# Kernel tuning notes

Hardware: AMD Instinct MI355X
Metric: run time of the kernel (lower is better)

## Reference

```python
"""Hybrid streaming encoder trunk: one inference step for two request groups sharing weights.

Each of DEPTH layers:
  xn = RMSNorm(x)
  z  = xn @ W_in   (single combined projection; columns partitioned into
       [u_A | v_A | B | C | h | gate_A | gate_B])
  Mixer A (gMLP spatial gating, 128-position chunks, GMLP_GROUPS head groups):
       u, v = GELU(u_A), LayerNorm(GELU(v_A));  a = u * (tril(W_s[g]) v + b_s[g])
  Mixer B (short gated convolution): bconv = B * causal_depthwise_conv3(C * h)
  merge: m = sigmoid(gate_A) * (a @ W_pA) + sigmoid(gate_B) * (bconv @ W_pB)
  x = x + m @ W_o
  x = x + SwiGLU(RMSNorm(x))
Final RMSNorm.

Inputs:
  x_prompt   (BATCH, SEQ, D_MODEL)         first SEQ frames of new streams (positions 0..SEQ-1)
  x_sample   (DEC_BATCH, DEC_SEQ, D_MODEL) next frames of running streams (positions PAST_LEN..)
  state_conv (DEPTH, DEC_BATCH, CONV_WIDTH-1, WIDTH_B)  last 2 conv-input rows (C*h) per layer
  weights (see setup_inputs)
Outputs (tuple):
  y_prompt          (BATCH, SEQ, D_MODEL)
  y_sample          (DEC_BATCH, DEC_SEQ, D_MODEL)
  new_conv_prompt   (DEPTH, BATCH, CONV_WIDTH-1, WIDTH_B)       conv state left by the prompt group
  new_conv_sample   (DEPTH, DEC_BATCH, CONV_WIDTH-1, WIDTH_B)   updated conv state of the sample group
  new_gmlp_v_sample (DEPTH, DEC_BATCH, DEC_SEQ, WIDTH_A)        v rows of the new (partial) gMLP chunk
"""
import jax, jax.numpy as jnp
from jax import lax
import numpy as np

D_MODEL = 1024
BATCH = 32
SEQ = 2048
DEPTH = 4
DEC_BATCH = 32
DEC_SEQ = 32

GMLP_CHUNK = 128
GMLP_GROUPS = 8
WIDTH_A = D_MODEL
GMLP_HEAD = WIDTH_A // GMLP_GROUPS
WIDTH_B = D_MODEL
CONV_WIDTH = 3
D_FF = ((8 * D_MODEL // 3 + 255) // 256) * 256
EPS = 1e-6
SPLITS = (WIDTH_A, WIDTH_A, WIDTH_B, WIDTH_B, WIDTH_B, D_MODEL, D_MODEL)
IN_COLS = sum(SPLITS)
SPLIT_IDX = tuple(int(i) for i in np.cumsum(SPLITS)[:-1])


def rmsnorm(x, g):
    xf = x.astype(jnp.float32)
    r = lax.rsqrt(jnp.mean(xf * xf, axis=-1, keepdims=True) + EPS)
    return (xf * r).astype(x.dtype) * g


def layernorm(x, g, b):
    xf = x.astype(jnp.float32)
    mu = jnp.mean(xf, axis=-1, keepdims=True)
    var = jnp.mean(jnp.square(xf - mu), axis=-1, keepdims=True)
    return ((xf - mu) * lax.rsqrt(var + EPS)).astype(x.dtype) * g + b


def spatial_gate(v, w_s, b_s):
    """Causal per-group position mixing inside 128-position chunks.
    v: (B, L, WIDTH_A), chunks start at position 0 of v. w_s: (G, 128, 128), b_s: (G, 128)."""
    bsz, L, _ = v.shape
    n_chunks = -(-L // GMLP_CHUNK)
    pad = n_chunks * GMLP_CHUNK - L
    vp = jnp.pad(v, ((0, 0), (0, pad), (0, 0)))
    vr = vp.reshape(bsz, n_chunks, GMLP_CHUNK, GMLP_GROUPS, GMLP_HEAD)
    mask = jnp.tril(jnp.ones((GMLP_CHUNK, GMLP_CHUNK), dtype=bool))
    ws = jnp.where(mask[None], w_s, jnp.zeros_like(w_s))
    out = jnp.einsum('gij,bcjgd->bcigd', ws, vr) + b_s.T[None, None, :, :, None]
    return out.reshape(bsz, n_chunks * GMLP_CHUNK, WIDTH_A)[:, :L]


def mixer(xn, conv_prev, w_in, ln_g, ln_b, w_s, b_s, conv_w, w_pa, w_pb, w_o):
    """xn: (B, L, D); conv_prev: (B, 2, WIDTH_B). Returns (out, new conv rows, v rows)."""
    z = xn @ w_in
    u_a, v_a, bg, cg, hh, ga, gb = jnp.split(z, SPLIT_IDX, axis=-1)
    u = jax.nn.gelu(u_a, approximate=False)
    v = layernorm(jax.nn.gelu(v_a, approximate=False), ln_g, ln_b)
    a = u * spatial_gate(v, w_s, b_s)
    L = xn.shape[1]
    xc = jnp.concatenate([conv_prev, cg * hh], axis=1)
    conv = conv_w[0] * xc[:, :L] + conv_w[1] * xc[:, 1:L + 1] + conv_w[2] * xc[:, 2:]
    bconv = bg * conv
    m = jax.nn.sigmoid(ga) * (a @ w_pa) + jax.nn.sigmoid(gb) * (bconv @ w_pb)
    return m @ w_o, xc[:, -(CONV_WIDTH - 1):], v


def swiglu(x, w_gate, w_up, w_down):
    return (jax.nn.silu(x @ w_gate) * (x @ w_up)) @ w_down


def trunk(x, conv_states, norm_mix, w_in, ln_g, ln_b, w_s, b_s, conv_w,
          w_pa, w_pb, w_o, norm_ffn, w_gate, w_up, w_down, norm_final):
    new_conv, new_v = [], []
    for l in range(DEPTH):
        mo, c_new, v_rows = mixer(rmsnorm(x, norm_mix[l]), conv_states[l], w_in[l], ln_g[l], ln_b[l],
                                  w_s[l], b_s[l], conv_w[l], w_pa[l], w_pb[l], w_o[l])
        x = x + mo
        x = x + swiglu(rmsnorm(x, norm_ffn[l]), w_gate[l], w_up[l], w_down[l])
        new_conv.append(c_new)
        new_v.append(v_rows)
    return rmsnorm(x, norm_final), jnp.stack(new_conv), jnp.stack(new_v)


def setup_inputs(seed: int = 0) -> dict:
    key = jax.random.key(seed)
    ks = jax.random.split(key, 20)
    f32 = jnp.float32
    def nrm(k, shape, scale):
        return jax.random.normal(k, shape, f32) * scale
    return {
        "x_prompt": nrm(ks[0], (BATCH, SEQ, D_MODEL), 1.0),
        "x_sample": nrm(ks[1], (DEC_BATCH, DEC_SEQ, D_MODEL), 1.0),
        "state_conv": nrm(ks[2], (DEPTH, DEC_BATCH, CONV_WIDTH - 1, WIDTH_B), 1.0),
        "norm_mix": 1.0 + nrm(ks[3], (DEPTH, D_MODEL), 0.02),
        "w_in": nrm(ks[4], (DEPTH, D_MODEL, IN_COLS), D_MODEL ** -0.5),
        "gmlp_ln_g": 1.0 + nrm(ks[5], (DEPTH, WIDTH_A), 0.02),
        "gmlp_ln_b": nrm(ks[6], (DEPTH, WIDTH_A), 0.02),
        "w_s": nrm(ks[7], (DEPTH, GMLP_GROUPS, GMLP_CHUNK, GMLP_CHUNK), GMLP_CHUNK ** -0.5),
        "b_s": 1.0 + nrm(ks[8], (DEPTH, GMLP_GROUPS, GMLP_CHUNK), 0.02),
        "conv_w": nrm(ks[9], (DEPTH, CONV_WIDTH, WIDTH_B), CONV_WIDTH ** -0.5),
        "w_pa": nrm(ks[10], (DEPTH, WIDTH_A, D_MODEL), WIDTH_A ** -0.5),
        "w_pb": nrm(ks[11], (DEPTH, WIDTH_B, D_MODEL), WIDTH_B ** -0.5),
        "w_o": nrm(ks[12], (DEPTH, D_MODEL, D_MODEL), 0.5 * D_MODEL ** -0.5),
        "norm_ffn": 1.0 + nrm(ks[13], (DEPTH, D_MODEL), 0.02),
        "w_gate": nrm(ks[14], (DEPTH, D_MODEL, D_FF), D_MODEL ** -0.5),
        "w_up": nrm(ks[15], (DEPTH, D_MODEL, D_FF), D_MODEL ** -0.5),
        "w_down": nrm(ks[16], (DEPTH, D_FF, D_MODEL), 0.5 * D_FF ** -0.5),
        "norm_final": 1.0 + nrm(ks[17], (D_MODEL,), 0.02),
    }


def reference(x_prompt, x_sample, state_conv, norm_mix, w_in, gmlp_ln_g, gmlp_ln_b, w_s, b_s,
              conv_w, w_pa, w_pb, w_o, norm_ffn, w_gate, w_up, w_down, norm_final):
    params = (norm_mix, w_in, gmlp_ln_g, gmlp_ln_b, w_s, b_s, conv_w,
              w_pa, w_pb, w_o, norm_ffn, w_gate, w_up, w_down, norm_final)
    zero_conv = jnp.zeros((DEPTH, x_prompt.shape[0], CONV_WIDTH - 1, WIDTH_B), dtype=x_prompt.dtype)
    y_prompt, new_conv_prompt, _ = trunk(x_prompt, zero_conv, *params)
    y_sample, new_conv_sample, new_gmlp_v_sample = trunk(x_sample, state_conv, *params)
    return (y_prompt, y_sample, new_conv_prompt, new_conv_sample, new_gmlp_v_sample)
```

## Files before the change

kernel.hip:

```cpp
#include <hip/hip_runtime.h>
#include <hip/hip_cooperative_groups.h>
#include <cstdio>
#include <cstdint>
namespace cg = cooperative_groups;

#ifndef PHASE_MASK
#define PHASE_MASK 511
#endif
#ifndef PROBE_DUP
#define PROBE_DUP 0
#endif
#ifndef MK_MULTI
#define MK_MULTI 0
#endif

constexpr int MP = 65536, MS = 1024, MT = MP + MS, DM = 1024, NL = 4, DFF = 2816, NIN = 7168;
constexpr float EPS = 1e-6f;
constexpr size_t OUT_YS = (size_t)MP * DM, OUT_NCP = OUT_YS + (size_t)MS * DM, OUT_NCS = OUT_NCP + (size_t)NL * 32 * 2 * DM, OUT_V = OUT_NCS + (size_t)NL * 32 * 2 * DM;
constexpr size_t OUT_TOTAL = OUT_V + (size_t)NL * 32 * 32 * DM;

constexpr size_t MiB = (size_t)1 << 20;
constexpr size_t WS_SSQM = 0, WS_SSQF = 5 * MiB, WS_LNS = 10 * MiB;
constexpr size_t WS_CTL = 20 * MiB, CTL_BYTES = 16384;
constexpr size_t WS_W = 24 * MiB;
constexpr size_t LW_WIN = 0, LW_WPAB = LW_WIN + (size_t)NIN * DM * 2, LW_WO = LW_WPAB + (size_t)2048 * DM * 2, LW_WGU = LW_WO + (size_t)DM * DM * 2,
                 LW_WD = LW_WGU + (size_t)2 * DFF * DM * 2, LW_WSP = LW_WD + (size_t)DM * DFF * 2, LW_WSS = LW_WSP + (size_t)8 * 128 * 128 * 2, LW_BYTES = LW_WSS + (size_t)8 * 128 * 128 * 2;
constexpr size_t WS_XB = 176 * MiB;
constexpr size_t WS_AB = 306 * MiB;
constexpr size_t WS_GV = 566 * MiB;
constexpr size_t WS_CH = 696 * MiB;
constexpr size_t WS_END = 826 * MiB;
static_assert(WS_W + NL * LW_BYTES <= WS_XB, "weights overflow");

namespace pg8 {
#define PG8_LAS __attribute__((address_space(3)))
typedef unsigned short bf16_t;
typedef short bf16x8 __attribute__((ext_vector_type(8)));
typedef float f32x4 __attribute__((ext_vector_type(4)));
typedef float f32x2 __attribute__((ext_vector_type(2)));
typedef unsigned u32x4 __attribute__((ext_vector_type(4)));
typedef unsigned u32x2 __attribute__((ext_vector_type(2)));
constexpr int BM = 256, BK = 64, HALF = 128, HTB = HALF * BK * 2, STAGE_BYTES = 8 * HTB, NXCD = 8, WGM = 8;

__host__ __device__ __forceinline__ int lds_byte(int r, int c) { const int st = (r >> 4) * 2 + (c >> 5), rr = r & 15, cc = c & 31, ob = rr * 64 + cc * 2; return st * 1024 + (ob ^ (((ob >> 9) & 1) << 5)); }
__host__ __device__ __forceinline__ void stage_rc(int b, int& R, int& C) { const int st = b / 1024, sb = b % 1024, swz = sb ^ (((sb >> 9) & 1) << 5); R = (st >> 1) * 16 + swz / 64; C = (st & 1) * 32 + (swz % 64) / 2; }
__host__ __device__ __forceinline__ int perm32(int rho) { const int n = rho >> 4, i = rho & 15; return 8 * (i >> 2) + 4 * n + (i & 3); }

struct Unit { int pm, pn; };
struct Gemm { const bf16_t* A; const bf16_t* Bt; int M, N, K, lda, asplit_pn, asplit_off; };

struct StaticOrder {
    int nM, nN, nwg, G, c;
    __host__ __device__ void init(int M, int N, int G_, int c_) { nM = M / BM; nN = N / BM; nwg = nM * nN; G = G_; c = c_; }
    __host__ __device__ bool next(int i, Unit& u) const {
        const long L = (long)i * G + c; if (L >= nwg) return false;
        int wgid = (int)L; { const int q = nwg / NXCD, r = nwg % NXCD, xcd = wgid % NXCD, off = wgid / NXCD; wgid = (xcd < r ? xcd * (q + 1) : r * (q + 1) + (xcd - r) * q) + off; }
        const int nig = WGM * nN, gid = wgid / nig, fm = gid * WGM, gsz = (nM - fm) < WGM ? (nM - fm) : WGM;
        u.pm = fm + ((wgid % nig) % gsz); u.pn = (wgid % nig) / gsz; return true;
    }
    __device__ __forceinline__ void a_ready(const Unit&) const {}
    __device__ __forceinline__ void done(const Unit&) const {}
};

__device__ __forceinline__ unsigned cvt_pk_bf16(float lo, float hi) { unsigned r; asm volatile("v_cvt_pk_bf16_f32 %0, %1, %2" : "=v"(r) : "v"(lo), "v"(hi)); return r; }
__device__ __forceinline__ float bf_lo(unsigned w) { return __uint_as_float(w << 16); }
__device__ __forceinline__ float bf_hi(unsigned w) { return __uint_as_float(w & 0xffff0000u); }
__device__ __forceinline__ f32x2 gelu_pk(f32x2 v) {
    const f32x2 av = __builtin_elementwise_abs(v), d = av * 0.2316418882f + 1.0f;
    f32x2 t; t.x = __builtin_amdgcn_rcpf(d.x); t.y = __builtin_amdgcn_rcpf(d.y);
    f32x2 q = t * 0.5307027145f + (-0.7265760135f); q = q * t + 0.7107068705f; q = q * t + (-0.142248368f); q = q * t + 0.127414796f; q = q * t;
    const f32x2 s = (v * v) * (-0.72134752044f);
    f32x2 e; e.x = __builtin_amdgcn_exp2f(s.x); e.y = __builtin_amdgcn_exp2f(s.y);
    const f32x2 m = v * (q * e), r = v - m;
    f32x2 o; o.x = v.x < 0.f ? m.x : r.x; o.y = v.y < 0.f ? m.y : r.y; return o;
}
__device__ __forceinline__ f32x4 gelu4(f32x4 v) { const f32x2 a = gelu_pk((f32x2){v[0], v[1]}), b = gelu_pk((f32x2){v[2], v[3]}); return (f32x4){a.x, a.y, b.x, b.y}; }
__device__ __forceinline__ float sigmoidf_(float x) { return __builtin_amdgcn_rcpf(1.0f + __builtin_amdgcn_exp2f(x * -1.44269504f)); }
__device__ __forceinline__ f32x4 sigmoid4(f32x4 v) { return (f32x4){sigmoidf_(v[0]), sigmoidf_(v[1]), sigmoidf_(v[2]), sigmoidf_(v[3])}; }
__device__ __forceinline__ u32x4 pack8(f32x4 v0, f32x4 v1) { u32x4 w; w.x = cvt_pk_bf16(v0[0], v0[1]); w.y = cvt_pk_bf16(v0[2], v0[3]); w.z = cvt_pk_bf16(v1[0], v1[1]); w.w = cvt_pk_bf16(v1[2], v1[3]); return w; }
__device__ __forceinline__ float rstd_of(const float* slots, int row) { const f32x4* s = (const f32x4*)(slots + (size_t)row * 16); const f32x4 t = (s[0] + s[1]) + (s[2] + s[3]);
    return __builtin_amdgcn_rsqf(((t[0] + t[1]) + (t[2] + t[3])) * (1.0f / 1024.0f) + EPS); }


struct EpiA {
    static constexpr bool PERM = true, AFTER_DRAIN = false;
    bf16_t* AB; bf16_t* GV; bf16_t* CH; const float* ssq; float* lns;
    __device__ __forceinline__ void operator()(const f32x4 (&acc)[2][2][4][2], const Unit& u, int wr, int wc, int fr, int fq) const {
        const int row0 = u.pm * BM + wr * 64 + fr, cw = wc * 32 + 8 * fq, pn = u.pn;
        if (pn < 4) {
#pragma unroll
            for (int ai = 0; ai < 2; ++ai)
#pragma unroll
                for (int m = 0; m < 4; ++m) { const int row = row0 + ai * HALF + m * 16; const float rs = rstd_of(ssq, row); bf16_t* rowp = AB + (size_t)row * 2048 + pn * 256 + cw;
#pragma unroll
                    for (int bj = 0; bj < 2; ++bj) *(u32x4*)(rowp + bj * HALF) = pack8(gelu4(acc[ai][bj][m][0] * rs), gelu4(acc[ai][bj][m][1] * rs)); }
        } else if (pn < 8) {
#pragma unroll
            for (int ai = 0; ai < 2; ++ai)
#pragma unroll
                for (int m = 0; m < 4; ++m) { const int row = row0 + ai * HALF + m * 16; const float rs = rstd_of(ssq, row); bf16_t* rowp = GV + (size_t)row * 1024 + (pn - 4) * 256 + cw;
                    float s = 0.f, q = 0.f;
#pragma unroll
                    for (int bj = 0; bj < 2; ++bj) { const u32x4 w = pack8(gelu4(acc[ai][bj][m][0] * rs), gelu4(acc[ai][bj][m][1] * rs)); *(u32x4*)(rowp + bj * HALF) = w;
#pragma unroll
                        for (int e = 0; e < 4; ++e) { const float a = bf_lo(w[e]), b = bf_hi(w[e]); s += a + b; q += a * a + b * b; } }
                    s += __shfl_xor(s, 16); s += __shfl_xor(s, 32); q += __shfl_xor(q, 16); q += __shfl_xor(q, 32);
                    if (fq == 0) *(f32x2*)(lns + ((size_t)row * 16 + (pn - 4) * 4 + wc) * 2) = (f32x2){s, q}; }
        } else if (pn < 12) {
#pragma unroll
            for (int ai = 0; ai < 2; ++ai)
#pragma unroll
                for (int m = 0; m < 4; ++m) { const int row = row0 + ai * HALF + m * 16; const float rs = rstd_of(ssq, row); bf16_t* rowp = AB + (size_t)row * 2048 + 1024 + (pn - 8) * 256 + cw;
#pragma unroll
                    for (int bj = 0; bj < 2; ++bj) *(u32x4*)(rowp + bj * HALF) = pack8(acc[ai][bj][m][0] * rs, acc[ai][bj][m][1] * rs); }
        } else {
#pragma unroll
            for (int ai = 0; ai < 2; ++ai)
#pragma unroll
                for (int m = 0; m < 4; ++m) { const int row = row0 + ai * HALF + m * 16; const float rs = rstd_of(ssq, row); const float rs2 = rs * rs;
                    *(u32x4*)(CH + (size_t)row * 1024 + (pn - 12) * 128 + cw) = pack8(acc[ai][0][m][0] * acc[ai][1][m][0] * rs2, acc[ai][0][m][1] * acc[ai][1][m][1] * rs2); }
        }
    }
};
struct EpiC {
    static constexpr bool PERM = true, AFTER_DRAIN = false;
    bf16_t* T;
    __device__ __forceinline__ void operator()(const f32x4 (&acc)[2][2][4][2], const Unit& u, int wr, int wc, int fr, int fq) const {
        const int row0 = u.pm * BM + wr * 64 + fr, cw = u.pn * 256 + wc * 32 + 8 * fq;
#pragma unroll
        for (int ai = 0; ai < 2; ++ai)
#pragma unroll
            for (int m = 0; m < 4; ++m) { bf16_t* rowp = T + (size_t)(row0 + ai * HALF + m * 16) * 2048 + cw;
#pragma unroll
                for (int bj = 0; bj < 2; ++bj) *(u32x4*)(rowp + bj * HALF) = pack8(acc[ai][bj][m][0], acc[ai][bj][m][1]); }
    }
};
struct EpiD {
    static constexpr bool PERM = true, AFTER_DRAIN = false;
    const bf16_t* T; bf16_t* MM; const float* ssq;
    __device__ __forceinline__ void operator()(const f32x4 (&acc)[2][2][4][2], const Unit& u, int wr, int wc, int fr, int fq) const {
        const int row0 = u.pm * BM + wr * 64 + fr, cw = u.pn * 128 + wc * 32 + 8 * fq;
#pragma unroll
        for (int ai = 0; ai < 2; ++ai)
#pragma unroll
            for (int m = 0; m < 4; ++m) { const int row = row0 + ai * HALF + m * 16; const float rs = rstd_of(ssq, row);
                const u32x4 t1 = *(const u32x4*)(T + (size_t)row * 2048 + cw), t2 = *(const u32x4*)(T + (size_t)row * 2048 + 1024 + cw);
                const f32x4 a0 = sigmoid4(acc[ai][0][m][0] * rs), a1 = sigmoid4(acc[ai][0][m][1] * rs), b0 = sigmoid4(acc[ai][1][m][0] * rs), b1 = sigmoid4(acc[ai][1][m][1] * rs);
                const f32x4 p0 = {bf_lo(t1[0]), bf_hi(t1[0]), bf_lo(t1[1]), bf_hi(t1[1])}, p1 = {bf_lo(t1[2]), bf_hi(t1[2]), bf_lo(t1[3]), bf_hi(t1[3])};
                const f32x4 q0 = {bf_lo(t2[0]), bf_hi(t2[0]), bf_lo(t2[1]), bf_hi(t2[1])}, q1 = {bf_lo(t2[2]), bf_hi(t2[2]), bf_lo(t2[3]), bf_hi(t2[3])};
                *(u32x4*)(MM + (size_t)row * 1024 + cw) = pack8(a0 * p0 + b0 * q0, a1 * p1 + b1 * q1); }
    }
};
struct EpiRes {
    static constexpr bool PERM = false, AFTER_DRAIN = false;
    const float* xold_p; const float* xold_s; float* xout; bf16_t* xb; float* ssq;
    __device__ __forceinline__ void operator()(const f32x4 (&acc)[2][2][4][2], const Unit& u, int wr, int wc, int fr, int fq) const {
        const int row0 = u.pm * BM + wr * 64 + fr, col0 = u.pn * BM + wc * 32 + 4 * fq;
        const float* xo = (u.pm < MP / BM) ? xold_p : xold_s - (size_t)MP * DM;
#pragma unroll
        for (int ai = 0; ai < 2; ++ai)
#pragma unroll
            for (int m = 0; m < 4; ++m) { const int row = row0 + ai * HALF + m * 16; const size_t off = (size_t)row * DM + col0; float q = 0.f;
#pragma unroll
                for (int bj = 0; bj < 2; ++bj)
#pragma unroll
                    for (int n = 0; n < 2; ++n) { const f32x4 xv = *(const f32x4*)(xo + off + bj * HALF + n * 16) + acc[ai][bj][m][n];
                        *(f32x4*)(xout + off + bj * HALF + n * 16) = xv; q += (xv[0] * xv[0] + xv[1] * xv[1]) + (xv[2] * xv[2] + xv[3] * xv[3]);
                        u32x2 w; w.x = cvt_pk_bf16(xv[0], xv[1]); w.y = cvt_pk_bf16(xv[2], xv[3]); *(u32x2*)(xb + off + bj * HALF + n * 16) = w; }
                q += __shfl_xor(q, 16); q += __shfl_xor(q, 32);
                if (fq == 0) ssq[(size_t)row * 16 + u.pn * 4 + wc] = q;
                asm volatile("" ::: "memory"); }
    }
};
struct EpiF {
    static constexpr bool PERM = true, AFTER_DRAIN = false;
    bf16_t* H; const float* ssq;
    __device__ __forceinline__ void operator()(const f32x4 (&acc)[2][2][4][2], const Unit& u, int wr, int wc, int fr, int fq) const {
        const int row0 = u.pm * BM + wr * 64 + fr, cw = u.pn * 128 + wc * 32 + 8 * fq;
#pragma unroll
        for (int ai = 0; ai < 2; ++ai)
#pragma unroll
            for (int m = 0; m < 4; ++m) { const int row = row0 + ai * HALF + m * 16; const float rs = rstd_of(ssq, row);
                const f32x4 g0 = acc[ai][0][m][0] * rs, g1 = acc[ai][0][m][1] * rs, u0 = acc[ai][1][m][0] * rs, u1 = acc[ai][1][m][1] * rs;
                *(u32x4*)(H + (size_t)row * DFF + cw) = pack8(g0 * sigmoid4(g0) * u0, g1 * sigmoid4(g1) * u1); }
    }
};

template <class Epi, class Sched>
__device__ __forceinline__ void gemm_phase(PG8_LAS unsigned char* lds, const Gemm g, const Sched& S, const Epi& E) {
    int tid = threadIdx.x; asm volatile("" : "+v"(tid));
    const int wid = __builtin_amdgcn_readfirstlane(tid >> 6), lane = tid & 63, wr = wid >> 2, wc = wid & 3, fr = lane & 15, fq = lane >> 4;
    const int K = g.K, nt = K / BK, lda = g.lda;
    unsigned voffA[2], voffB[2];
#pragma unroll
    for (int i = 0; i < 2; ++i) { int R, C; stage_rc(tid * 16 + i * 8192, R, C); const int Rb = Epi::PERM ? ((R & ~31) + perm32(R & 31)) : R;
        voffA[i] = (unsigned)(R * lda + C) * 2u; voffB[i] = (unsigned)(Rb * K + C) * 2u; }
    const size_t kstep = (size_t)(BK * 2);
    const size_t hstepA = (size_t)HALF * lda * 2, hstepB = (size_t)HALF * K * 2;
    const size_t tstepA = 2 * hstepA, tstepB = 2 * hstepB;
    const unsigned ldsw = (unsigned)wid * 1024u;
    const int aoff = lds_byte(wr * 64 + fr, fq * 8), boff = lds_byte(wc * 32 + fr, fq * 8);
#define PG8_SA(b, h) (((b) * 2 + (h)) * HTB)
#define PG8_SB(b, h) ((4 + (b) * 2 + (h)) * HTB)
#define PG8_STAGE(bufoff, gbase, voff) do { _Pragma("unroll") for (int _i = 0; _i < 2; ++_i) \
        __builtin_amdgcn_global_load_lds((const unsigned*)((const char*)(gbase) + (voff)[_i]), (PG8_LAS unsigned*)(lds + (bufoff) + ldsw + _i * 8192), 16, 0, 0); } while (0)
#define PG8_LDA(dst, b, h) do { _Pragma("unroll") for (int m = 0; m < 4; ++m) _Pragma("unroll") for (int k = 0; k < 2; ++k) dst[m][k] = *(const PG8_LAS bf16x8*)(lds + PG8_SA(b, h) + aoff + m * 2048 + k * 1024); } while (0)
#define PG8_LDB(dst, b, h) do { _Pragma("unroll") for (int n = 0; n < 2; ++n) _Pragma("unroll") for (int k = 0; k < 2; ++k) dst[n][k] = *(const PG8_LAS bf16x8*)(lds + PG8_SB(b, h) + boff + n * 2048 + k * 1024); } while (0)
#define PG8_MMA(ai, bj, At, Bt) do { __builtin_amdgcn_s_setprio(1); _Pragma("unroll") for (int m = 0; m < 4; ++m) _Pragma("unroll") for (int n = 0; n < 2; ++n) _Pragma("unroll") for (int k = 0; k < 2; ++k) \
        acc[ai][bj][m][n] = __builtin_amdgcn_mfma_f32_16x16x32_bf16(Bt[n][k], At[m][k], acc[ai][bj][m][n], 0, 0, 0); __builtin_amdgcn_s_setprio(0); } while (0)
#define PG8_WAIT_V(n) asm volatile("s_waitcnt vmcnt(" #n ")" ::: "memory")
#define PG8_WAIT_L(n) asm volatile("s_waitcnt lgkmcnt(" #n ")" ::: "memory")
#define PG8_BAR __builtin_amdgcn_s_barrier()
#define PG8_SCHED __builtin_amdgcn_sched_barrier(0)
#define PG8_APTR(u) ((const char*)g.A + (size_t)(u).pm * tstepA + (((u).pn >= g.asplit_pn) ? (size_t)g.asplit_off * 2 : (size_t)0))
    Unit cur, nxt; int ui = 0;
    if (!S.next(0, cur)) return;
    f32x4 acc[2][2][4][2];
#pragma unroll
    for (int a = 0; a < 2; ++a)
#pragma unroll
        for (int b = 0; b < 2; ++b)
#pragma unroll
            for (int m = 0; m < 4; ++m)
#pragma unroll
                for (int n = 0; n < 2; ++n) acc[a][b][m][n] = (f32x4){0.f, 0.f, 0.f, 0.f};
    bf16x8 At[4][2], B0[2][2], B1[2][2];
    const char* cA = PG8_APTR(cur); const char* cB = (const char*)g.Bt + (size_t)cur.pn * tstepB;
    S.a_ready(cur);
    PG8_STAGE(PG8_SB(0, 0), cB, voffB); PG8_STAGE(PG8_SA(0, 0), cA, voffA); PG8_STAGE(PG8_SB(0, 1), cB + hstepB, voffB); PG8_STAGE(PG8_SA(0, 1), cA + hstepA, voffA);
    if (wr == 1) PG8_BAR;
    PG8_WAIT_V(4); PG8_BAR;
    PG8_STAGE(PG8_SB(1, 0), cB + kstep, voffB); PG8_STAGE(PG8_SA(1, 0), cA + kstep, voffA); PG8_STAGE(PG8_SB(1, 1), cB + hstepB + kstep, voffB);
    PG8_WAIT_V(6); PG8_BAR;
    for (;;) {
        const bool has_next = S.next(ui + 1, nxt);
        const char* nA = has_next ? PG8_APTR(nxt) : cA; const char* nB = has_next ? (const char*)g.Bt + (size_t)nxt.pn * tstepB : cB;
        for (int t = 0; t < nt; t += 2) {
            const bool last = (t == nt - 2);
            const char* a1 = cA + (size_t)(t + 1) * kstep;
            const char* a2 = last ? nA : cA + (size_t)(t + 2) * kstep; const char* b2 = last ? nB : cB + (size_t)(t + 2) * kstep;
            const char* a3 = a2 + kstep; const char* b3 = b2 + kstep;
            if (last && has_next) S.a_ready(nxt);
            PG8_LDB(B0, 0, 0); PG8_SCHED; PG8_LDA(At, 0, 0); PG8_STAGE(PG8_SA(1, 1), a1 + hstepA, voffA);
            PG8_WAIT_L(8); PG8_BAR; PG8_WAIT_L(0); PG8_MMA(0, 0, At, B0); PG8_BAR; PG8_SCHED;
            PG8_LDB(B1, 0, 1); PG8_STAGE(PG8_SB(0, 0), b2, voffB);
            PG8_BAR; PG8_WAIT_L(0); PG8_MMA(0, 1, At, B1); PG8_BAR;
            PG8_LDA(At, 0, 1); PG8_STAGE(PG8_SA(0, 0), a2, voffA);
            PG8_BAR; PG8_WAIT_L(0); PG8_MMA(1, 0, At, B0); PG8_BAR; PG8_SCHED;
            PG8_STAGE(PG8_SB(0, 1), b2 + hstepB, voffB);
            PG8_WAIT_V(6); PG8_BAR; PG8_MMA(1, 1, At, B1); PG8_BAR;
            PG8_LDB(B0, 1, 0); PG8_SCHED; PG8_LDA(At, 1, 0); PG8_STAGE(PG8_SA(0, 1), a2 + hstepA, voffA);
            PG8_WAIT_L(8); PG8_BAR; PG8_WAIT_L(0); PG8_MMA(0, 0, At, B0); PG8_BAR; PG8_SCHED;
            PG8_LDB(B1, 1, 1); PG8_STAGE(PG8_SB(1, 0), b3, voffB);
            PG8_BAR; PG8_WAIT_L(0); PG8_MMA(0, 1, At, B1); PG8_BAR;
            PG8_LDA(At, 1, 1); PG8_STAGE(PG8_SA(1, 0), a3, voffA);
            PG8_BAR; PG8_WAIT_L(0); PG8_MMA(1, 0, At, B0); PG8_BAR; PG8_SCHED;
            PG8_STAGE(PG8_SB(1, 1), b3 + hstepB, voffB);
            PG8_WAIT_V(6); PG8_BAR; PG8_MMA(1, 1, At, B1); PG8_BAR;
        }
        E(acc, cur, wr, wc, fr, fq); S.done(cur);
        if (!has_next) break;
#pragma unroll
        for (int a = 0; a < 2; ++a)
#pragma unroll
            for (int b = 0; b < 2; ++b)
// ... 103 lines not shown
    float* mr = (float*)(lds + 128 * VT_PITCH * 2);
    int tid = threadIdx.x; asm volatile("" : "+v"(tid));
    const int lane = tid & 63, w = tid >> 6, fr = lane & 15, fq = lane >> 4;
    const int jg = tid >> 5, cq = tid & 31;
    const int ci = tid & 15;
    const int nks = (w >> 1) + 1;
    for (int item = blockIdx.x; item < (MT / 128) * 8; item += gridDim.x) {
        const int ct = item >> 3, g = item & 7, row0 = ct * 128, c0 = g * 128; const bool smp = ct >= MP / 128;
        const f32x4 lg = *(const f32x4*)(p.ln_g + l * DM + c0 + 4 * cq), lb = *(const f32x4*)(p.ln_b + l * DM + c0 + 4 * cq);
        const bf16_t* Wsrc = (const bf16_t*)(lw + (smp ? LW_WSS : LW_WSP)) + g * 16384 + (16 * w + fr) * 128 + 8 * fq;
        bf16x8 wf[4];
#pragma unroll
        for (int ks = 0; ks < 4; ++ks) wf[ks] = *(const bf16x8*)(Wsrc + 32 * ks);
        const int irow = 16 * w + fr; const float bs = p.b_s[(l * 8 + g) * 128 + (smp ? (irow & 31) : irow)];
        const float* cwp = p.conv_w + (size_t)l * 3 * DM + c0 + 8 * ci;
        const f32x4 w0a = *(const f32x4*)(cwp), w0b = *(const f32x4*)(cwp + 4), w1a = *(const f32x4*)(cwp + DM), w1b = *(const f32x4*)(cwp + DM + 4), w2a = *(const f32x4*)(cwp + 2 * DM), w2b = *(const f32x4*)(cwp + 2 * DM + 4);
        const f32x4* sl = (const f32x4*)(lns + (size_t)(row0 + (tid >> 2)) * 32 + (tid & 3) * 8);
        const f32x4 sl0 = sl[0], sl1 = sl[1];
        u32x2 gv[8];
#pragma unroll
        for (int jj = 0; jj < 8; ++jj) gv[jj] = *(const u32x2*)(GV + (size_t)(row0 + 8 * jg + jj) * DM + c0 + 4 * cq);
        bf16_t* rowp = AB + (size_t)(row0 + irow) * 2048 + c0 + 8 * fq;
        u32x4 uu[4];
#pragma unroll
        for (int pp = 0; pp < 4; ++pp) uu[pp] = *(const u32x4*)(rowp + 32 * pp);
        { float sm = (sl0[0] + sl0[2]) + (sl1[0] + sl1[2]), sq = (sl0[1] + sl0[3]) + (sl1[1] + sl1[3]);
          sm += __shfl_xor(sm, 1); sq += __shfl_xor(sq, 1); sm += __shfl_xor(sm, 2); sq += __shfl_xor(sq, 2);
          if ((tid & 3) == 0) { const float mean = sm * (1.0f / 1024.0f), var = sq * (1.0f / 1024.0f) - mean * mean; mr[2 * (tid >> 2)] = mean; mr[2 * (tid >> 2) + 1] = __builtin_amdgcn_rsqf(fmaxf(var, 0.f) + EPS); } }
        __syncthreads();
        { float v[8][4];
#pragma unroll
          for (int jj = 0; jj < 8; ++jj) { const float mean = mr[2 * (8 * jg + jj)], rstd = mr[2 * (8 * jg + jj) + 1];
              v[jj][0] = (bf_lo(gv[jj].x) - mean) * rstd * lg[0] + lb[0]; v[jj][1] = (bf_hi(gv[jj].x) - mean) * rstd * lg[1] + lb[1];
              v[jj][2] = (bf_lo(gv[jj].y) - mean) * rstd * lg[2] + lb[2]; v[jj][3] = (bf_hi(gv[jj].y) - mean) * rstd * lg[3] + lb[3];
              if (smp) *(f32x4*)(p.out + OUT_V + ((size_t)l * MS + (row0 + 8 * jg + jj - MP)) * DM + c0 + 4 * cq) = (f32x4){v[jj][0], v[jj][1], v[jj][2], v[jj][3]}; }
#pragma unroll
          for (int e = 0; e < 4; ++e) { u32x4 wv; wv.x = cvt_pk_bf16(v[0][e], v[1][e]); wv.y = cvt_pk_bf16(v[2][e], v[3][e]); wv.z = cvt_pk_bf16(v[4][e], v[5][e]); wv.w = cvt_pk_bf16(v[6][e], v[7][e]);
              *(u32x4*)(vT + (4 * cq + e) * VT_PITCH + 8 * jg) = wv; } }
        u32x4 ch0[4], ch1[4], ch2[4], bg[4];
#pragma unroll
        for (int vv = 0; vv < 4; ++vv) { const int i = (tid >> 4) + 32 * vv, row = row0 + i, c = c0 + 8 * ci; const int pos = smp ? ((row - MP) & 31) : (row & 2047);
            const u32x4 z4 = {0u, 0u, 0u, 0u};
            ch0[vv] = *(const u32x4*)(CH + (size_t)row * DM + c);
            ch1[vv] = (pos >= 1) ? *(const u32x4*)(CH + (size_t)(row - 1) * DM + c) : z4;
            ch2[vv] = (pos >= 2) ? *(const u32x4*)(CH + (size_t)(row - 2) * DM + c) : z4;
            bg[vv] = *(const u32x4*)(AB + (size_t)row * 2048 + 1024 + c); }
        __syncthreads();
        { f32x4 acc[8];
#pragma unroll
          for (int dt = 0; dt < 8; ++dt) acc[dt] = (f32x4){0.f, 0.f, 0.f, 0.f};
#pragma unroll
          for (int ks = 0; ks < 4; ++ks) if (ks < nks) {
#pragma unroll
              for (int dt = 0; dt < 8; ++dt) { const int d = 32 * (dt >> 1) + 8 * (fr >> 2) + 4 * (dt & 1) + (fr & 3);
                  const bf16x8 vf = *(const bf16x8*)(vT + d * VT_PITCH + 32 * ks + 8 * fq);
                  acc[dt] = __builtin_amdgcn_mfma_f32_16x16x32_bf16(vf, wf[ks], acc[dt], 0, 0, 0); } }
#pragma unroll
          for (int pp = 0; pp < 4; ++pp) { const f32x4 s0 = acc[2 * pp] + bs, s1 = acc[2 * pp + 1] + bs;
              const f32x4 u0 = {bf_lo(uu[pp][0]), bf_hi(uu[pp][0]), bf_lo(uu[pp][1]), bf_hi(uu[pp][1])}, u1 = {bf_lo(uu[pp][2]), bf_hi(uu[pp][2]), bf_lo(uu[pp][3]), bf_hi(uu[pp][3])};
              *(u32x4*)(rowp + 32 * pp) = pg8::pack8(u0 * s0, u1 * s1); } }
#pragma unroll
        for (int vv = 0; vv < 4; ++vv) { const int i = (tid >> 4) + 32 * vv, row = row0 + i, c = c0 + 8 * ci; const int pos = smp ? ((row - MP) & 31) : (row & 2047);
            float f0[8], f1[8], f2[8], o[8];
#pragma unroll
            for (int e = 0; e < 4; ++e) { f0[2 * e] = bf_lo(ch0[vv][e]); f0[2 * e + 1] = bf_hi(ch0[vv][e]); f1[2 * e] = bf_lo(ch1[vv][e]); f1[2 * e + 1] = bf_hi(ch1[vv][e]); f2[2 * e] = bf_lo(ch2[vv][e]); f2[2 * e + 1] = bf_hi(ch2[vv][e]); }
            if (smp && pos < 2) { const int sq = (row - MP) >> 5; const float* stp = p.state_conv + ((size_t)(l * 32 + sq) * 2) * DM + c;
                if (pos == 0) { const f32x4 a = *(const f32x4*)(stp + DM), bq = *(const f32x4*)(stp + DM + 4); f1[0] = a[0]; f1[1] = a[1]; f1[2] = a[2]; f1[3] = a[3]; f1[4] = bq[0]; f1[5] = bq[1]; f1[6] = bq[2]; f1[7] = bq[3]; }
                { const float* s2 = stp + (pos == 0 ? 0 : DM); const f32x4 a = *(const f32x4*)(s2), bq = *(const f32x4*)(s2 + 4); f2[0] = a[0]; f2[1] = a[1]; f2[2] = a[2]; f2[3] = a[3]; f2[4] = bq[0]; f2[5] = bq[1]; f2[6] = bq[2]; f2[7] = bq[3]; } }
#pragma unroll
            for (int e = 0; e < 4; ++e) { o[e] = w0a[e] * f2[e] + w1a[e] * f1[e] + w2a[e] * f0[e]; o[4 + e] = w0b[e] * f2[4 + e] + w1b[e] * f1[4 + e] + w2b[e] * f0[4 + e]; }
            u32x4 ov;
#pragma unroll
            for (int e = 0; e < 4; ++e) ov[e] = cvt_pk_bf16(o[2 * e] * bf_lo(bg[vv][e]), o[2 * e + 1] * bf_hi(bg[vv][e]));
            *(u32x4*)(AB + (size_t)row * 2048 + 1024 + c) = ov;
            const int lastpos = smp ? 31 : 2047;
            if (pos >= lastpos - 1) { float* op = smp ? p.out + OUT_NCS + (((size_t)l * 32 + ((row - MP) >> 5)) * 2 + (pos - (lastpos - 1))) * DM + c
                                                      : p.out + OUT_NCP + (((size_t)l * 32 + (row >> 11)) * 2 + (pos - (lastpos - 1))) * DM + c;
                *(f32x4*)op = (f32x4){f0[0], f0[1], f0[2], f0[3]}; *(f32x4*)(op + 4) = (f32x4){f0[4], f0[5], f0[6], f0[7]}; } }
        __syncthreads();
    }
}

__device__ __forceinline__ void final_norm_phase(const Params& p) {
    const float* ssq = (const float*)(p.ws + WS_SSQM);
    const size_t n4 = (size_t)MT * DM / 4;
    for (size_t i = (size_t)blockIdx.x * 512 + threadIdx.x; i < n4; i += (size_t)gridDim.x * 512) {
        const int row = (int)(i >> 8), c = (int)(i & 255) * 4; const float rs = pg8::rstd_of(ssq, row);
        const f32x4 g = *(const f32x4*)(p.norm_final + c); f32x4 v = ((f32x4*)p.out)[i]; v = v * rs * g; ((f32x4*)p.out)[i] = v; }
}

#define LAS __attribute__((address_space(3)))
#define XB_TMO      128
#define XB_XCNT(j)  (256  + 64 * (j))
#define XB_XSUB(j)  (1280 + 64 * (j))
#define XB_XGEN(j)  (2304 + 64 * (j))
#define XB_TOP      3328
#define XB_TOPGEN   3392
#define XCD_BAR_WORDS 3456
#define XB_SPIN_CAP (1u << 18)

__device__ __forceinline__ unsigned xb_ld(unsigned* p)              { return __hip_atomic_load(p, __ATOMIC_RELAXED, __HIP_MEMORY_SCOPE_AGENT); }
__device__ __forceinline__ unsigned xb_add(unsigned* p, unsigned v) { return __hip_atomic_fetch_add(p, v, __ATOMIC_RELAXED, __HIP_MEMORY_SCOPE_AGENT); }
__device__ __forceinline__ unsigned xb_xcc_id() { return (unsigned)__builtin_amdgcn_s_getreg((3 << 11) | 20) & 0xFu; }
#define XB_SPIN(cond, bar) do { unsigned _sp = 0; while (cond) { __builtin_amdgcn_s_sleep(1); \
    if ((++_sp & 255u) == 0u) { if (xb_ld(&(bar)[XB_TMO])) break; if (_sp > XB_SPIN_CAP) { atomicAdd(&(bar)[XB_TMO], 1u); break; } } } } while (0)

struct XcdBarrier {
    unsigned* bar; unsigned x;
    volatile LAS unsigned* st;
};

__device__ __forceinline__ XcdBarrier xcd_barrier_post(unsigned* bar, volatile LAS unsigned* st) {
    XcdBarrier b; b.bar = bar; b.x = xb_xcc_id(); b.st = st;
    if (threadIdx.x == 0) (void)xb_add(&bar[XB_XCNT(b.x)], 1u);
    return b;
}
__device__ __forceinline__ void xcd_barrier_complete(unsigned* bar, unsigned x, unsigned& nloc, unsigned& nx) {
    const unsigned G = gridDim.x * gridDim.y * gridDim.z;
    unsigned sum, cnt, mine, sp = 0u;
    for (;;) {
        sum = 0u; cnt = 0u; mine = 0u;
#pragma unroll
        for (unsigned j = 0; j < 16; ++j) { const unsigned c = xb_ld(&bar[XB_XCNT(j)]); sum += c; cnt += (c > 0u) ? 1u : 0u; mine = (j == x) ? c : mine; }
        if (sum == G) break;
        __builtin_amdgcn_s_sleep(1);
        if ((++sp & 255u) == 0u) { if (xb_ld(&bar[XB_TMO])) break; if (sp > XB_SPIN_CAP) { atomicAdd(&bar[XB_TMO], 1u); break; } }
    }
    nloc = mine > 0u ? mine : 1u; nx = cnt > 0u ? cnt : 1u;
}

__device__ __forceinline__ void xcd_barrier(const XcdBarrier& b) {
    asm volatile("s_waitcnt vmcnt(0)" ::: "memory");
    __syncthreads();
    if (threadIdx.x == 0) {
        unsigned* bar = b.bar;
        __builtin_amdgcn_s_waitcnt(0);
        unsigned nloc = b.st[0], nx = b.st[1];
        if (nloc == 0u) { xcd_barrier_complete(bar, b.x, nloc, nx); b.st[0] = nloc; b.st[1] = nx; }
        const unsigned old = xb_add(&bar[XB_XSUB(b.x)], 1u);
        const unsigned gen = old / nloc;
        if (old + 1u == (gen + 1u) * nloc) {
            __builtin_amdgcn_fence(__ATOMIC_RELEASE, "agent");
            asm volatile("s_waitcnt vmcnt(0)" ::: "memory");
            const unsigned og = xb_add(&bar[XB_TOP], 1u);
            const unsigned tg = og / nx;
            if (og + 1u == (tg + 1u) * nx) xb_add(&bar[XB_TOPGEN], 1u);
            else XB_SPIN(xb_ld(&bar[XB_TOPGEN]) == tg, bar);
            __builtin_amdgcn_fence(__ATOMIC_ACQUIRE, "agent");
            xb_add(&bar[XB_XGEN(b.x)], 1u);
            asm volatile("s_waitcnt vmcnt(0)" ::: "memory");
        } else {
            XB_SPIN(xb_ld(&bar[XB_XGEN(b.x)]) == gen, bar);
            __builtin_amdgcn_fence(__ATOMIC_ACQUIRE, "agent");
            asm volatile("s_waitcnt vmcnt(0)" ::: "memory");
        }
    }
    __syncthreads();
}

__global__ void __launch_bounds__(512, 2) mk_fwd(Params p) {
    extern __shared__ __attribute__((aligned(16))) unsigned char lds[];
    unsigned char* ws = p.ws;
    float* ssq_mix = (float*)(ws + WS_SSQM); float* ssq_ffn = (float*)(ws + WS_SSQF); float* lns = (float*)(ws + WS_LNS);
    bf16_t* XB = (bf16_t*)(ws + WS_XB); bf16_t* AB = (bf16_t*)(ws + WS_AB); bf16_t* GV = (bf16_t*)(ws + WS_GV); bf16_t* CH = (bf16_t*)(ws + WS_CH);
    bf16_t* T12 = GV; bf16_t* MMb = AB; bf16_t* Hb = AB;
    const int G = gridDim.x, c = blockIdx.x;
    PG8_LAS unsigned char* ring = (PG8_LAS unsigned char*)lds;
#if MK_MULTI
#define GRID_SYNC() do { } while (0)
#else
    cg::grid_group grid = cg::this_grid();
    volatile LAS unsigned* bst = (volatile LAS unsigned*)((LAS unsigned char*)lds + pg8::STAGE_BYTES);
    if (threadIdx.x < 2) bst[threadIdx.x] = 0u;
    __syncthreads();
    XcdBarrier xbar = xcd_barrier_post((unsigned*)(ws + WS_CTL), bst);
#define GRID_SYNC() do { if (ph == 0) grid.sync(); else xcd_barrier(xbar); } while (0)
#endif
    for (int ph = p.ph_lo; ph < p.ph_hi; ++ph) {
        if (ph == 0) { if (PHASE_MASK & 1) { if (PROBE_DUP & 512) p0_prologue(p, (float*)lds); p0_prologue(p, (float*)lds); } }
        else if (ph == NPHASE - 1) { if (PHASE_MASK & 2) final_norm_phase(p); }
        else {
            const int l = (ph - 1) / 7, s = (ph - 1) % 7;
            for (int rep_ = 0; rep_ < (((PROBE_DUP >> s) & 1) ? 2 : 1); ++rep_) {
            const unsigned char* lw = ws + WS_W + (size_t)l * LW_BYTES;
            if (s == 0) { if (PHASE_MASK & 4) {
                pg8::Gemm g{XB, (const bf16_t*)(lw + LW_WIN), MT, 5120, DM, DM, 1 << 30, 0}; pg8::StaticOrder S; S.init(MT, 5120, G, c);
                pg8::EpiA E{AB, GV, CH, ssq_mix, lns};
                pg8::gemm_phase<pg8::EpiA, pg8::StaticOrder>(ring, g, S, E); }
            } else if (s == 1) {
                if (PHASE_MASK & 8) gate_conv_phase(p, l, lds);
            } else if (s == 2) { if (PHASE_MASK & 16) {
                pg8::Gemm g{AB, (const bf16_t*)(lw + LW_WPAB), MT, 2048, DM, 2048, 4, 1024}; pg8::StaticOrder S; S.init(MT, 2048, G, c);
                pg8::EpiC E{T12};
                pg8::gemm_phase<pg8::EpiC, pg8::StaticOrder>(ring, g, S, E); }
            } else if (s == 3) { if (PHASE_MASK & 32) {
                pg8::Gemm g{XB, (const bf16_t*)(lw + LW_WIN) + (size_t)5120 * DM, MT, 2048, DM, DM, 1 << 30, 0}; pg8::StaticOrder S; S.init(MT, 2048, G, c);
                pg8::EpiD E{T12, MMb, ssq_mix};
                pg8::gemm_phase<pg8::EpiD, pg8::StaticOrder>(ring, g, S, E); }
            } else if (s == 4) { if (PHASE_MASK & 64) {
                pg8::Gemm g{MMb, (const bf16_t*)(lw + LW_WO), MT, DM, DM, DM, 1 << 30, 0}; pg8::StaticOrder S; S.init(MT, DM, G, c);
                pg8::EpiRes E{l == 0 ? p.x_prompt : p.out, l == 0 ? p.x_sample : p.out + OUT_YS, p.out, XB, ssq_ffn};
                pg8::gemm_phase<pg8::EpiRes, pg8::StaticOrder>(ring, g, S, E); }
            } else if (s == 5) { if (PHASE_MASK & 128) {
                pg8::Gemm g{XB, (const bf16_t*)(lw + LW_WGU), MT, 2 * DFF, DM, DM, 1 << 30, 0}; pg8::StaticOrder S; S.init(MT, 2 * DFF, G, c);
                pg8::EpiF E{Hb, ssq_ffn};
                pg8::gemm_phase<pg8::EpiF, pg8::StaticOrder>(ring, g, S, E); }
            } else { if (PHASE_MASK & 256) {
                pg8::Gemm g{Hb, (const bf16_t*)(lw + LW_WD), MT, DM, DFF, DFF, 1 << 30, 0}; pg8::StaticOrder S; S.init(MT, DM, G, c);
                pg8::EpiRes E{p.out, p.out + OUT_YS, p.out, XB, ssq_mix};
                pg8::gemm_phase<pg8::EpiRes, pg8::StaticOrder>(ring, g, S, E); }
            }
            }
        }
        if (ph + 1 < p.ph_hi) { GRID_SYNC(); }
    }
}

extern "C" void kernel_launch(void* const* d_in, const int* in_sizes, int n_in, void* d_out, int out_size, void* d_ws, size_t ws_size, hipStream_t stream) {
    static int grid = 0;
    if (grid == 0) {
        if (n_in != 18 || in_sizes[0] != MP * DM || (size_t)out_size != OUT_TOTAL || ws_size < WS_END) {
            fprintf(stderr, "kernel_launch: unexpected shapes: n_in %d in0 %d out %d ws %zu (need %zu)\n", n_in, n_in > 0 ? in_sizes[0] : -1, out_size, ws_size, (size_t)WS_END); grid = -1; return; }
        int dev = 0, cus = 0, per_cu = 0;
        (void)hipGetDevice(&dev); (void)hipDeviceGetAttribute(&cus, hipDeviceAttributeMultiprocessorCount, dev);
        if (hipFuncSetAttribute((const void*)mk_fwd, hipFuncAttributeMaxDynamicSharedMemorySize, LDS_BYTES) != hipSuccess) { fprintf(stderr, "kernel_launch: hipFuncSetAttribute failed\n"); grid = -1; return; }
        if (hipOccupancyMaxActiveBlocksPerMultiprocessor(&per_cu, (const void*)mk_fwd, 512, LDS_BYTES) != hipSuccess || per_cu < 1) { fprintf(stderr, "kernel_launch: occupancy query says %d\n", per_cu); per_cu = 1; }
        (void)hipGetLastError();
        grid = cus * 1;
        fprintf(stderr, "kernel_launch: cus %d per_cu %d grid %d\n", cus, per_cu, grid);
    }
    if (grid < 0) return;
    if (hipMemsetAsync((char*)d_ws + WS_CTL, 0, CTL_BYTES, stream) != hipSuccess) { fprintf(stderr, "kernel_launch: memset failed\n"); return; }
    Params p{};
    const float** pp = (const float**)&p;
    for (int i = 0; i < 18; ++i) pp[i] = (const float*)d_in[i];
    p.out = (float*)d_out; p.ws = (unsigned char*)d_ws;
#if MK_MULTI
    for (int ph = 0; ph < NPHASE; ++ph) { p.ph_lo = ph; p.ph_hi = ph + 1; hipLaunchKernelGGL(mk_fwd, dim3(grid), dim3(512), LDS_BYTES, stream, p); }
#else
    p.ph_lo = 0; p.ph_hi = NPHASE;
    void* args[] = {&p};
    hipError_t e = hipLaunchCooperativeKernel((const void*)mk_fwd, dim3(grid), dim3(512), args, LDS_BYTES, stream);
    if (e != hipSuccess) fprintf(stderr, "kernel_launch: cooperative launch failed: %s (grid %d)\n", hipGetErrorString(e), grid);
#endif
}
```

Before: 13.28 ms.

## Keep residual stream in bf16 only and share row rstd via wave shuffles

Result: faster. 11.76 ms (-11.4%).

```diff
diff --git a/kernel.hip b/kernel.hip
--- a/kernel.hip
+++ b/kernel.hip
@@ -81,24 +81,37 @@
 __device__ __forceinline__ float rstd_of(const float* slots, int row) { const f32x4* s = (const f32x4*)(slots + (size_t)row * 16); const f32x4 t = (s[0] + s[1]) + (s[2] + s[3]);
     return __builtin_amdgcn_rsqf(((t[0] + t[1]) + (t[2] + t[3])) * (1.0f / 1024.0f) + EPS); }
 
+__device__ __forceinline__ void wave_rstd(const float* slots, int rowbase, int lane, int fr, float (&rs)[2][4]) {
+    float val[2];
+#pragma unroll
+    for (int ai = 0; ai < 2; ++ai) { const f32x4* s = (const f32x4*)(slots + (size_t)(rowbase + ai * HALF + lane) * 16); const f32x4 t = (s[0] + s[1]) + (s[2] + s[3]);
+        val[ai] = __builtin_amdgcn_rsqf(((t[0] + t[1]) + (t[2] + t[3])) * (1.0f / 1024.0f) + EPS); }
+#pragma unroll
+    for (int ai = 0; ai < 2; ++ai)
+#pragma unroll
+        for (int m = 0; m < 4; ++m) rs[ai][m] = __shfl(val[ai], m * 16 + fr);
+}
+__device__ __forceinline__ f32x4 unpk_lo(u32x4 w) { return (f32x4){bf_lo(w[0]), bf_hi(w[0]), bf_lo(w[1]), bf_hi(w[1])}; }
+__device__ __forceinline__ f32x4 unpk_hi(u32x4 w) { return (f32x4){bf_lo(w[2]), bf_hi(w[2]), bf_lo(w[3]), bf_hi(w[3])}; }
 
 struct EpiA {
     static constexpr bool PERM = true, AFTER_DRAIN = false;
     bf16_t* AB; bf16_t* GV; bf16_t* CH; const float* ssq; float* lns;
     __device__ __forceinline__ void operator()(const f32x4 (&acc)[2][2][4][2], const Unit& u, int wr, int wc, int fr, int fq) const {
         const int row0 = u.pm * BM + wr * 64 + fr, cw = wc * 32 + 8 * fq, pn = u.pn;
+        float rsv[2][4]; wave_rstd(ssq, u.pm * BM + wr * 64, fr + 16 * fq, fr, rsv);
         if (pn < 4) {
 #pragma unroll
             for (int ai = 0; ai < 2; ++ai)
 #pragma unroll
-                for (int m = 0; m < 4; ++m) { const int row = row0 + ai * HALF + m * 16; const float rs = rstd_of(ssq, row); bf16_t* rowp = AB + (size_t)row * 2048 + pn * 256 + cw;
+                for (int m = 0; m < 4; ++m) { const int row = row0 + ai * HALF + m * 16; const float rs = rsv[ai][m]; bf16_t* rowp = AB + (size_t)row * 2048 + pn * 256 + cw;
 #pragma unroll
                     for (int bj = 0; bj < 2; ++bj) *(u32x4*)(rowp + bj * HALF) = pack8(gelu4(acc[ai][bj][m][0] * rs), gelu4(acc[ai][bj][m][1] * rs)); }
         } else if (pn < 8) {
 #pragma unroll
             for (int ai = 0; ai < 2; ++ai)
 #pragma unroll
-                for (int m = 0; m < 4; ++m) { const int row = row0 + ai * HALF + m * 16; const float rs = rstd_of(ssq, row); bf16_t* rowp = GV + (size_t)row * 1024 + (pn - 4) * 256 + cw;
+                for (int m = 0; m < 4; ++m) { const int row = row0 + ai * HALF + m * 16; const float rs = rsv[ai][m]; bf16_t* rowp = GV + (size_t)row * 1024 + (pn - 4) * 256 + cw;
                     float s = 0.f, q = 0.f;
 #pragma unroll
                     for (int bj = 0; bj < 2; ++bj) { const u32x4 w = pack8(gelu4(acc[ai][bj][m][0] * rs), gelu4(acc[ai][bj][m][1] * rs)); *(u32x4*)(rowp + bj * HALF) = w;
@@ -110,14 +123,14 @@
 #pragma unroll
             for (int ai = 0; ai < 2; ++ai)
 #pragma unroll
-                for (int m = 0; m < 4; ++m) { const int row = row0 + ai * HALF + m * 16; const float rs = rstd_of(ssq, row); bf16_t* rowp = AB + (size_t)row * 2048 + 1024 + (pn - 8) * 256 + cw;
+                for (int m = 0; m < 4; ++m) { const int row = row0 + ai * HALF + m * 16; const float rs = rsv[ai][m]; bf16_t* rowp = AB + (size_t)row * 2048 + 1024 + (pn - 8) * 256 + cw;
 #pragma unroll
                     for (int bj = 0; bj < 2; ++bj) *(u32x4*)(rowp + bj * HALF) = pack8(acc[ai][bj][m][0] * rs, acc[ai][bj][m][1] * rs); }
         } else {
 #pragma unroll
             for (int ai = 0; ai < 2; ++ai)
 #pragma unroll
-                for (int m = 0; m < 4; ++m) { const int row = row0 + ai * HALF + m * 16; const float rs = rstd_of(ssq, row); const float rs2 = rs * rs;
+                for (int m = 0; m < 4; ++m) { const int row = row0 + ai * HALF + m * 16; const float rs = rsv[ai][m]; const float rs2 = rs * rs;
                     *(u32x4*)(CH + (size_t)row * 1024 + (pn - 12) * 128 + cw) = pack8(acc[ai][0][m][0] * acc[ai][1][m][0] * rs2, acc[ai][0][m][1] * acc[ai][1][m][1] * rs2); }
         }
     }
@@ -140,36 +153,46 @@
     const bf16_t* T; bf16_t* MM; const float* ssq;
     __device__ __forceinline__ void operator()(const f32x4 (&acc)[2][2][4][2], const Unit& u, int wr, int wc, int fr, int fq) const {
         const int row0 = u.pm * BM + wr * 64 + fr, cw = u.pn * 128 + wc * 32 + 8 * fq;
-#pragma unroll
-        for (int ai = 0; ai < 2; ++ai)
-#pragma unroll
-            for (int m = 0; m < 4; ++m) { const int row = row0 + ai * HALF + m * 16; const float rs = rstd_of(ssq, row);
-                const u32x4 t1 = *(const u32x4*)(T + (size_t)row * 2048 + cw), t2 = *(const u32x4*)(T + (size_t)row * 2048 + 1024 + cw);
+        float rsv[2][4]; wave_rstd(ssq, u.pm * BM + wr * 64, fr + 16 * fq, fr, rsv);
+#pragma unroll
+        for (int ai = 0; ai < 2; ++ai) {
+            u32x4 tt[4][2];
+#pragma unroll
+            for (int m = 0; m < 4; ++m) { const bf16_t* tp = T + (size_t)(row0 + ai * HALF + m * 16) * 2048 + cw; tt[m][0] = *(const u32x4*)tp; tt[m][1] = *(const u32x4*)(tp + 1024); }
+#pragma unroll
+            for (int m = 0; m < 4; ++m) { const int row = row0 + ai * HALF + m * 16; const float rs = rsv[ai][m];
+                const u32x4 t1 = tt[m][0], t2 = tt[m][1];
                 const f32x4 a0 = sigmoid4(acc[ai][0][m][0] * rs), a1 = sigmoid4(acc[ai][0][m][1] * rs), b0 = sigmoid4(acc[ai][1][m][0] * rs), b1 = sigmoid4(acc[ai][1][m][1] * rs);
                 const f32x4 p0 = {bf_lo(t1[0]), bf_hi(t1[0]), bf_lo(t1[1]), bf_hi(t1[1])}, p1 = {bf_lo(t1[2]), bf_hi(t1[2]), bf_lo(t1[3]), bf_hi(t1[3])};
                 const f32x4 q0 = {bf_lo(t2[0]), bf_hi(t2[0]), bf_lo(t2[1]), bf_hi(t2[1])}, q1 = {bf_lo(t2[2]), bf_hi(t2[2]), bf_lo(t2[3]), bf_hi(t2[3])};
                 *(u32x4*)(MM + (size_t)row * 1024 + cw) = pack8(a0 * p0 + b0 * q0, a1 * p1 + b1 * q1); }
+            asm volatile("" ::: "memory");
+        }
     }
 };
 struct EpiRes {
-    static constexpr bool PERM = false, AFTER_DRAIN = false;
-    const float* xold_p; const float* xold_s; float* xout; bf16_t* xb; float* ssq;
+    static constexpr bool PERM = true, AFTER_DRAIN = false;
+    bf16_t* xb; float* ssq;
     __device__ __forceinline__ void operator()(const f32x4 (&acc)[2][2][4][2], const Unit& u, int wr, int wc, int fr, int fq) const {
-        const int row0 = u.pm * BM + wr * 64 + fr, col0 = u.pn * BM + wc * 32 + 4 * fq;
-        const float* xo = (u.pm < MP / BM) ? xold_p : xold_s - (size_t)MP * DM;
-#pragma unroll
-        for (int ai = 0; ai < 2; ++ai)
-#pragma unroll
-            for (int m = 0; m < 4; ++m) { const int row = row0 + ai * HALF + m * 16; const size_t off = (size_t)row * DM + col0; float q = 0.f;
-#pragma unroll
-                for (int bj = 0; bj < 2; ++bj)
-#pragma unroll
-                    for (int n = 0; n < 2; ++n) { const f32x4 xv = *(const f32x4*)(xo + off + bj * HALF + n * 16) + acc[ai][bj][m][n];
-                        *(f32x4*)(xout + off + bj * HALF + n * 16) = xv; q += (xv[0] * xv[0] + xv[1] * xv[1]) + (xv[2] * xv[2] + xv[3] * xv[3]);
-                        u32x2 w; w.x = cvt_pk_bf16(xv[0], xv[1]); w.y = cvt_pk_bf16(xv[2], xv[3]); *(u32x2*)(xb + off + bj * HALF + n * 16) = w; }
+        const int row0 = u.pm * BM + wr * 64 + fr, cw = u.pn * BM + wc * 32 + 8 * fq;
+#pragma unroll
+        for (int ai = 0; ai < 2; ++ai) {
+            u32x4 xo[4][2];
+#pragma unroll
+            for (int m = 0; m < 4; ++m)
+#pragma unroll
+                for (int bj = 0; bj < 2; ++bj) xo[m][bj] = *(const u32x4*)(xb + (size_t)(row0 + ai * HALF + m * 16) * DM + cw + bj * HALF);
+#pragma unroll
+            for (int m = 0; m < 4; ++m) { const int row = row0 + ai * HALF + m * 16; float q = 0.f;
+#pragma unroll
+                for (int bj = 0; bj < 2; ++bj) { const u32x4 w = pack8(acc[ai][bj][m][0] + unpk_lo(xo[m][bj]), acc[ai][bj][m][1] + unpk_hi(xo[m][bj]));
+                    *(u32x4*)(xb + (size_t)row * DM + cw + bj * HALF) = w;
+#pragma unroll
+                    for (int e = 0; e < 4; ++e) { const float a = bf_lo(w[e]), b = bf_hi(w[e]); q += a * a + b * b; } }
                 q += __shfl_xor(q, 16); q += __shfl_xor(q, 32);
-                if (fq == 0) ssq[(size_t)row * 16 + u.pn * 4 + wc] = q;
-                asm volatile("" ::: "memory"); }
+                if (fq == 0) ssq[(size_t)row * 16 + u.pn * 4 + wc] = q; }
+            asm volatile("" ::: "memory");
+        }
     }
 };
 struct EpiF {
@@ -177,10 +200,11 @@
     bf16_t* H; const float* ssq;
     __device__ __forceinline__ void operator()(const f32x4 (&acc)[2][2][4][2], const Unit& u, int wr, int wc, int fr, int fq) const {
         const int row0 = u.pm * BM + wr * 64 + fr, cw = u.pn * 128 + wc * 32 + 8 * fq;
+        float rsv[2][4]; wave_rstd(ssq, u.pm * BM + wr * 64, fr + 16 * fq, fr, rsv);
 #pragma unroll
         for (int ai = 0; ai < 2; ++ai)
 #pragma unroll
-            for (int m = 0; m < 4; ++m) { const int row = row0 + ai * HALF + m * 16; const float rs = rstd_of(ssq, row);
+            for (int m = 0; m < 4; ++m) { const int row = row0 + ai * HALF + m * 16; const float rs = rsv[ai][m];
                 const f32x4 g0 = acc[ai][0][m][0] * rs, g1 = acc[ai][0][m][1] * rs, u0 = acc[ai][1][m][0] * rs, u1 = acc[ai][1][m][1] * rs;
                 *(u32x4*)(H + (size_t)row * DFF + cw) = pack8(g0 * sigmoid4(g0) * u0, g1 * sigmoid4(g1) * u1); }
     }
@@ -450,11 +474,12 @@
 }
 
 __device__ __forceinline__ void final_norm_phase(const Params& p) {
-    const float* ssq = (const float*)(p.ws + WS_SSQM);
-    const size_t n4 = (size_t)MT * DM / 4;
-    for (size_t i = (size_t)blockIdx.x * 512 + threadIdx.x; i < n4; i += (size_t)gridDim.x * 512) {
-        const int row = (int)(i >> 8), c = (int)(i & 255) * 4; const float rs = pg8::rstd_of(ssq, row);
-        const f32x4 g = *(const f32x4*)(p.norm_final + c); f32x4 v = ((f32x4*)p.out)[i]; v = v * rs * g; ((f32x4*)p.out)[i] = v; }
+    const float* ssq = (const float*)(p.ws + WS_SSQM); const bf16_t* xb = (const bf16_t*)(p.ws + WS_XB);
+    const size_t n8 = (size_t)MT * DM / 8;
+    for (size_t i = (size_t)blockIdx.x * 512 + threadIdx.x; i < n8; i += (size_t)gridDim.x * 512) {
+        const int row = (int)(i >> 7), c = (int)(i & 127) * 8; const float rs = pg8::rstd_of(ssq, row);
+        const u32x4 w = *(const u32x4*)(xb + i * 8); const f32x4 g0 = *(const f32x4*)(p.norm_final + c), g1 = *(const f32x4*)(p.norm_final + c + 4);
+        ((f32x4*)p.out)[2 * i] = pg8::unpk_lo(w) * rs * g0; ((f32x4*)p.out)[2 * i + 1] = pg8::unpk_hi(w) * rs * g1; }
 }
 
 #define LAS __attribute__((address_space(3)))
@@ -567,7 +592,7 @@
                 pg8::gemm_phase<pg8::EpiD, pg8::StaticOrder>(ring, g, S, E); }
             } else if (s == 4) { if (PHASE_MASK & 64) {
                 pg8::Gemm g{MMb, (const bf16_t*)(lw + LW_WO), MT, DM, DM, DM, 1 << 30, 0}; pg8::StaticOrder S; S.init(MT, DM, G, c);
-                pg8::EpiRes E{l == 0 ? p.x_prompt : p.out, l == 0 ? p.x_sample : p.out + OUT_YS, p.out, XB, ssq_ffn};
+                pg8::EpiRes E{XB, ssq_ffn};
                 pg8::gemm_phase<pg8::EpiRes, pg8::StaticOrder>(ring, g, S, E); }
             } else if (s == 5) { if (PHASE_MASK & 128) {
                 pg8::Gemm g{XB, (const bf16_t*)(lw + LW_WGU), MT, 2 * DFF, DM, DM, 1 << 30, 0}; pg8::StaticOrder S; S.init(MT, 2 * DFF, G, c);
@@ -575,7 +600,7 @@
                 pg8::gemm_phase<pg8::EpiF, pg8::StaticOrder>(ring, g, S, E); }
             } else { if (PHASE_MASK & 256) {
                 pg8::Gemm g{Hb, (const bf16_t*)(lw + LW_WD), MT, DM, DFF, DFF, 1 << 30, 0}; pg8::StaticOrder S; S.init(MT, DM, G, c);
-                pg8::EpiRes E{p.out, p.out + OUT_YS, p.out, XB, ssq_mix};
+                pg8::EpiRes E{XB, ssq_mix};
                 pg8::gemm_phase<pg8::EpiRes, pg8::StaticOrder>(ring, g, S, E); }
             }
             }
```
